# Optimization experiments

Hardware: AMD Instinct MI355X
Metric: run time of the kernel (lower is better)

The kernel has to match this reference:

```python
"""One inference step of a 1-layer hybrid streaming encoder (Griffin-style parallel branches).

Layer (per layer l < DEPTH):
  xn = RMSNorm(x)
  [x_rnn | x_pool | gate_logits] = xn @ w_in        (one combined input projection)
  branch A: causal depthwise conv (width 4) -> RG-LRU (block-diagonal gates, per-token scan)
  branch B: multi-scale causal trailing-mean pooling (windows 2,4,8,16 on 4 channel groups),
            minus the token, per-group linear map, per-channel scale
  merged = sigmoid(g_A) * (A @ w_br_lru) + sigmoid(g_B) * (B @ w_br_pool)
  x = x + merged @ w_out
  x = x + ConvFFN(RMSNorm(x))    (up-projection -> causal depthwise conv width 3 -> GeGLU -> down)
final RMSNorm.

Inputs:
  x_prompt (BATCH, SEQ, D_MODEL)           first SEQ frames of new streams (positions 0..SEQ-1)
  x_sample (DEC_BATCH, DEC_SEQ, D_MODEL)   next frames of running streams (positions PAST_LEN..)
  state_lru_h    (DEPTH, DEC_BATCH, D_RNN)                 RG-LRU hidden state
  state_lru_conv (DEPTH, DEC_BATCH, LRU_CONV-1, D_RNN)     last 3 RG-LRU conv input rows
  state_pool     (DEPTH, DEC_BATCH, POOL_HIST, D_POOL)     last 15 pooling input rows
  state_ffn_conv (DEPTH, DEC_BATCH, FFN_CONV-1, 2*D_FF)    last 2 up-projected FFN rows
  followed by the weights (leading DEPTH axis per layer, norm_final shared).
Output tuple:
  (y_prompt (BATCH, SEQ, D_MODEL), y_sample (DEC_BATCH, DEC_SEQ, D_MODEL),
   new_lru_h_prompt (DEPTH, BATCH, D_RNN), new_lru_conv_prompt (DEPTH, BATCH, 3, D_RNN),
   new_pool_prompt (DEPTH, BATCH, 15, D_POOL), new_ffn_conv_prompt (DEPTH, BATCH, 2, 2*D_FF),
   new_lru_h_sample (DEPTH, DEC_BATCH, D_RNN), new_lru_conv_sample (DEPTH, DEC_BATCH, 3, D_RNN),
   new_pool_sample (DEPTH, DEC_BATCH, 15, D_POOL), new_ffn_conv_sample (DEPTH, DEC_BATCH, 2, 2*D_FF))
"""
import jax, jax.numpy as jnp
from jax import lax

D_MODEL = 1024
BATCH = 8
SEQ = 4096
DEPTH = 1
DEC_BATCH = 16
DEC_SEQ = 16
PAST_LEN = 2048

D_RNN = D_MODEL
N_LRU_BLOCKS = 16
LRU_BLOCK = D_RNN // N_LRU_BLOCKS
LRU_CONV = 4
LRU_C = 8.0
D_POOL = D_MODEL
POOL_WINDOWS = (2, 4, 8, 16)
N_POOL_GROUPS = len(POOL_WINDOWS)
POOL_GROUP = D_POOL // N_POOL_GROUPS
POOL_HIST = max(POOL_WINDOWS) - 1
N_BRANCH = 2
D_IN = D_RNN + D_POOL + N_BRANCH * D_MODEL
D_FF = 3 * D_MODEL
FFN_CONV = 3
EPS = 1e-6


def rmsnorm(x, g):
    xf = x.astype(jnp.float32)
    y = xf * lax.rsqrt(jnp.mean(xf * xf, axis=-1, keepdims=True) + EPS)
    return (y * g.astype(jnp.float32)).astype(x.dtype)


def causal_dwconv(x, prev, w, b):
    width = w.shape[0]
    t_len = x.shape[1]
    buf = jnp.concatenate([prev.astype(x.dtype), x], axis=1)
    y = buf[:, 0:t_len] * w[0]
    for k in range(1, width):
        y = y + buf[:, k:k + t_len] * w[k]
    return y + b, buf[:, -(width - 1):]


def rg_lru(u, h0, w_a, b_a, w_x, b_x, lam):
    bsz, t_len, _ = u.shape
    ub = u.reshape(bsz, t_len, N_LRU_BLOCKS, LRU_BLOCK)
    r = jax.nn.sigmoid(jnp.einsum('btnc,ncd->btnd', ub, w_a).reshape(bsz, t_len, D_RNN) + b_a)
    i = jax.nn.sigmoid(jnp.einsum('btnc,ncd->btnd', ub, w_x).reshape(bsz, t_len, D_RNN) + b_x)
    log_a = (-LRU_C * r.astype(jnp.float32)) * jax.nn.softplus(-lam.astype(jnp.float32))
    a = jnp.exp(log_a)
    mult = jnp.sqrt(-jnp.expm1(2.0 * log_a))
    b = mult * (i * u).astype(jnp.float32)
    b = b.at[:, 0].add(a[:, 0] * h0.astype(jnp.float32))

    def combine(left, right):
        a1, b1 = left
        a2, b2 = right
        return a1 * a2, a2 * b1 + b2

    _, h = lax.associative_scan(combine, (a, b), axis=1)
    return h.astype(u.dtype), h[:, -1]


def multiscale_pool(p, prev, offset, w_pool, scale):
    bsz, t_len, _ = p.shape
    buf = jnp.concatenate([prev.astype(p.dtype), p], axis=1)
    buf_f = buf.astype(jnp.float32)
    cs = jnp.concatenate([jnp.zeros((bsz, 1, D_POOL), jnp.float32), jnp.cumsum(buf_f, axis=1)], axis=1)
    end = cs[:, POOL_HIST + 1:]
    pos = offset + jnp.arange(t_len)
    outs = []
    for g, w in enumerate(POOL_WINDOWS):
        sl = slice(g * POOL_GROUP, (g + 1) * POOL_GROUP)
        start = POOL_HIST + 1 - w
        s = end[..., sl] - cs[:, start:start + t_len, sl]
        cnt = jnp.minimum(pos + 1, w).astype(jnp.float32)[None, :, None]
        outs.append(s / cnt)
    pooled = (jnp.concatenate(outs, axis=-1) - p.astype(jnp.float32)).astype(p.dtype)
    pooled = pooled.reshape(bsz, t_len, N_POOL_GROUPS, POOL_GROUP)
    y = jnp.einsum('btgc,gcd->btgd', pooled, w_pool).reshape(bsz, t_len, D_POOL) * scale
    return y, buf[:, -POOL_HIST:]


def conv_ffn(xn, prev, w_up, w_conv, b_conv, w_down):
    h = xn @ w_up
    h, new_buf = causal_dwconv(h, prev, w_conv, b_conv)
    g, v = h[..., :D_FF], h[..., D_FF:]
    return (jax.nn.gelu(g) * v) @ w_down, new_buf


def trunk_layer(x, h0, lru_buf, pool_buf, ffn_buf, offset,
                norm_mix, w_in, conv_lru_w, conv_lru_b, w_ra, b_ra, w_ix, b_ix, lru_lambda,
                w_pool, pool_scale, w_br_lru, w_br_pool, w_out,
                norm_ffn, w_up, conv_ffn_w, conv_ffn_b, w_down):
    bsz, t_len, _ = x.shape
    xn = rmsnorm(x, norm_mix)
    z = xn @ w_in
    x_rnn = z[..., :D_RNN]
    x_pool = z[..., D_RNN:D_RNN + D_POOL]
    gate_logits = z[..., D_RNN + D_POOL:].reshape(bsz, t_len, N_BRANCH, D_MODEL)
    u, new_lru_buf = causal_dwconv(x_rnn, lru_buf, conv_lru_w, conv_lru_b)
    h, h_last = rg_lru(u, h0, w_ra, b_ra, w_ix, b_ix, lru_lambda)
    pp, new_pool_buf = multiscale_pool(x_pool, pool_buf, offset, w_pool, pool_scale)
    gates = jax.nn.sigmoid(gate_logits)
    merged = gates[:, :, 0] * (h @ w_br_lru) + gates[:, :, 1] * (pp @ w_br_pool)
    x = x + merged @ w_out
    f, new_ffn_buf = conv_ffn(rmsnorm(x, norm_ffn), ffn_buf, w_up, conv_ffn_w, conv_ffn_b, w_down)
    x = x + f
    return x, h_last, new_lru_buf, new_pool_buf, new_ffn_buf


def run_stack(x, st_h, st_lru, st_pool, st_ffn, offset, layer_w, norm_final):
    hs, lrus, pools, ffns = [], [], [], []
    for l in range(DEPTH):
        x, h_last, lb, pb, fb = trunk_layer(x, st_h[l], st_lru[l], st_pool[l], st_ffn[l], offset,
                                           *[w[l] for w in layer_w])
        hs.append(h_last)
        lrus.append(lb)
        pools.append(pb)
        ffns.append(fb)
    return (rmsnorm(x, norm_final), jnp.stack(hs), jnp.stack(lrus), jnp.stack(pools), jnp.stack(ffns))


def setup_inputs(seed: int = 0) -> dict:
    key = jax.random.key(seed)
    ks = jax.random.split(key, 32)

    def nrm(k, shape, scale):
        return jax.random.normal(k, shape, jnp.float32) * scale

    u_lam = jax.random.uniform(ks[12], (DEPTH, D_RNN), jnp.float32, 0.9, 0.999)
    return {
        'x_prompt': nrm(ks[0], (BATCH, SEQ, D_MODEL), 1.0),
        'x_sample': nrm(ks[1], (DEC_BATCH, DEC_SEQ, D_MODEL), 1.0),
        'state_lru_h': nrm(ks[2], (DEPTH, DEC_BATCH, D_RNN), 0.5),
        'state_lru_conv': nrm(ks[3], (DEPTH, DEC_BATCH, LRU_CONV - 1, D_RNN), 1.0),
        'state_pool': nrm(ks[4], (DEPTH, DEC_BATCH, POOL_HIST, D_POOL), 1.0),
        'state_ffn_conv': nrm(ks[5], (DEPTH, DEC_BATCH, FFN_CONV - 1, 2 * D_FF), 1.0),
        'norm_mix': 1.0 + nrm(ks[6], (DEPTH, D_MODEL), 0.02),
        'w_in': nrm(ks[7], (DEPTH, D_MODEL, D_IN), D_MODEL ** -0.5),
        'conv_lru_w': nrm(ks[8], (DEPTH, LRU_CONV, D_RNN), 0.5),
        'conv_lru_b': nrm(ks[9], (DEPTH, D_RNN), 0.02),
        'w_ra': nrm(ks[10], (DEPTH, N_LRU_BLOCKS, LRU_BLOCK, LRU_BLOCK), LRU_BLOCK ** -0.5),
        'b_ra': nrm(ks[11], (DEPTH, D_RNN), 0.02),
        'w_ix': nrm(ks[13], (DEPTH, N_LRU_BLOCKS, LRU_BLOCK, LRU_BLOCK), LRU_BLOCK ** -0.5),
        'b_ix': nrm(ks[14], (DEPTH, D_RNN), 0.02),
        'lru_lambda': jnp.log(u_lam) - jnp.log1p(-u_lam),
        'w_pool': nrm(ks[15], (DEPTH, N_POOL_GROUPS, POOL_GROUP, POOL_GROUP), POOL_GROUP ** -0.5),
        'pool_scale': 1.0 + nrm(ks[16], (DEPTH, D_POOL), 0.02),
        'w_br_lru': nrm(ks[17], (DEPTH, D_RNN, D_MODEL), D_RNN ** -0.5),
        'w_br_pool': nrm(ks[18], (DEPTH, D_POOL, D_MODEL), D_POOL ** -0.5),
        'w_out': nrm(ks[19], (DEPTH, D_MODEL, D_MODEL), D_MODEL ** -0.5),
        'norm_ffn': 1.0 + nrm(ks[20], (DEPTH, D_MODEL), 0.02),
        'w_up': nrm(ks[21], (DEPTH, D_MODEL, 2 * D_FF), D_MODEL ** -0.5),
        'conv_ffn_w': nrm(ks[22], (DEPTH, FFN_CONV, 2 * D_FF), 0.5),
        'conv_ffn_b': nrm(ks[23], (DEPTH, 2 * D_FF), 0.02),
        'w_down': nrm(ks[24], (DEPTH, D_FF, D_MODEL), D_FF ** -0.5),
        'norm_final': 1.0 + nrm(ks[25], (D_MODEL,), 0.02),
    }


def reference(x_prompt, x_sample, state_lru_h, state_lru_conv, state_pool, state_ffn_conv,
              norm_mix, w_in, conv_lru_w, conv_lru_b, w_ra, b_ra, w_ix, b_ix, lru_lambda,
              w_pool, pool_scale, w_br_lru, w_br_pool, w_out,
              norm_ffn, w_up, conv_ffn_w, conv_ffn_b, w_down, norm_final):
    layer_w = (norm_mix, w_in, conv_lru_w, conv_lru_b, w_ra, b_ra, w_ix, b_ix, lru_lambda,
               w_pool, pool_scale, w_br_lru, w_br_pool, w_out,
               norm_ffn, w_up, conv_ffn_w, conv_ffn_b, w_down)
    dt = x_prompt.dtype
    p_h0 = jnp.zeros((DEPTH, BATCH, D_RNN), jnp.float32)
    p_lru0 = jnp.zeros((DEPTH, BATCH, LRU_CONV - 1, D_RNN), dt)
    p_pool0 = jnp.zeros((DEPTH, BATCH, POOL_HIST, D_POOL), dt)
    p_ffn0 = jnp.zeros((DEPTH, BATCH, FFN_CONV - 1, 2 * D_FF), dt)
    y_prompt, p_h, p_lru, p_pool, p_ffn = run_stack(x_prompt, p_h0, p_lru0, p_pool0, p_ffn0, 0,
                                                    layer_w, norm_final)
    y_sample, s_h, s_lru, s_pool, s_ffn = run_stack(x_sample, state_lru_h, state_lru_conv, state_pool,
                                                    state_ffn_conv, PAST_LEN, layer_w, norm_final)
    return (y_prompt, y_sample, p_h, p_lru, p_pool, p_ffn, s_h, s_lru, s_pool, s_ffn)
```

## Files before the change

### kernel.hip

```cpp
#include <hip/hip_runtime.h>
#include <cstdio>
#include <cstdint>
#define MK_ONE_LAUNCH 1
namespace pg8 {
#define PG8_LAS __attribute__((address_space(3)))
typedef unsigned short bf16_t;
typedef short bf16x8 __attribute__((ext_vector_type(8)));
typedef float f32x4 __attribute__((ext_vector_type(4)));
typedef unsigned u32x4 __attribute__((ext_vector_type(4)));
typedef unsigned u32x2 __attribute__((ext_vector_type(2)));
constexpr int BM = 256, BK = 64, HALF = 128, HTB = HALF * BK * 2  , STAGE_BYTES = 8 * HTB, NXCD = 8, WGM = 8;

__host__ __device__ __forceinline__ int lds_byte(int r, int c) { const int st = (r >> 4) * 2 + (c >> 5), rr = r & 15, cc = c & 31, ob = rr * 64 + cc * 2; return st * 1024 + (ob ^ (((ob >> 9) & 1) << 5)); }
__host__ __device__ __forceinline__ void stage_rc(int b, int& R, int& C) { const int st = b / 1024, sb = b % 1024, swz = sb ^ (((sb >> 9) & 1) << 5); R = (st >> 1) * 16 + swz / 64; C = (st & 1) * 32 + (swz % 64) / 2; }
__host__ __device__ __forceinline__ int perm32(int rho) { const int n = rho >> 4, i = rho & 15; return 8 * (i >> 2) + 4 * n + (i & 3); }
__host__ __device__ __forceinline__ int amap_row(int R) { return 128 * (R >> 6) + 8 * (R & 15) + ((R >> 4) & 3); }

struct Unit { int pm, pn; };
struct Gemm { const bf16_t* A; const bf16_t* Bt; int K, lda, ldb; };

struct StaticOrder {
    int nM, nN, nwg, G, c;
    __host__ __device__ void init(int M, int N, int G_, int c_) { nM = M / BM; nN = N / BM; nwg = nM * nN; G = G_; c = c_; }
    __host__ __device__ bool next(int i, Unit& u) const {
// ... 288 lines not shown
        const unsigned old = xb_add(&bar[XB_XSUB(b.x)], 1u);
        const unsigned gen = old / nloc;
        if (old + 1u == (gen + 1u) * nloc) {
            __builtin_amdgcn_fence(__ATOMIC_RELEASE, "agent");
            asm volatile("s_waitcnt vmcnt(0)" ::: "memory");
            const unsigned og = xb_add(&bar[XB_TOP], 1u);
            const unsigned tg = og / nx;
            if (og + 1u == (tg + 1u) * nx) xb_add(&bar[XB_TOPGEN], 1u);
            else XB_SPIN(xb_ld(&bar[XB_TOPGEN]) == tg, bar);
            __builtin_amdgcn_fence(__ATOMIC_ACQUIRE, "agent");
            xb_add(&bar[XB_XGEN(b.x)], 1u);
            asm volatile("s_waitcnt vmcnt(0)" ::: "memory");
        } else {
            XB_SPIN(xb_ld(&bar[XB_XGEN(b.x)]) == gen, bar);
            __builtin_amdgcn_fence(__ATOMIC_ACQUIRE, "agent");
            asm volatile("s_waitcnt vmcnt(0)" ::: "memory");
        }
    }
    __syncthreads();
}

struct KP {
    const float* in[26];
    float* out; unsigned char* ws;
    int ph_lo, ph_hi;
};
enum { I_XP = 0, I_XS, I_STH, I_STLC, I_STPOOL, I_STFFN, I_NMIX, I_WIN, I_CLW, I_CLB, I_WRA, I_BRA, I_WIX, I_BIX, I_LAM, I_WPOOL, I_PSCALE, I_WBRL, I_WBRP, I_WOUT, I_NFFN, I_WUP, I_CFW, I_CFB, I_WDN, I_NFIN };

using pg8::Unit;
struct EpiZ {
    static constexpr bool PERM = true, AMAP = false, MID = false;
    bf16* ZR; bf16* G;
    template <int NA, int NB> __device__ __forceinline__ void run(f32x4 (&acc)[NA][NB][4][2], const Unit& u, int rowoff, int coloff, int wr, int wc, int fr, int fq) const {
        const int row0 = u.pm * 256 + rowoff + wr * 64 + fr; const bool gate = u.pn >= 8;
        bf16* base = gate ? G : ZR; const int col0 = (u.pn & 7) * 256 + coloff + wc * 32 + 8 * fq;
#pragma unroll
        for (int ai = 0; ai < NA; ++ai)
#pragma unroll
            for (int m = 0; m < 4; ++m) { bf16* rowp = base + (size_t)(row0 + ai * 128 + m * 16) * 2048 + col0;
#pragma unroll
                for (int bj = 0; bj < NB; ++bj) { f32x4 v0 = acc[ai][bj][m][0], v1 = acc[ai][bj][m][1];
                    if (gate) {
#pragma unroll
                        for (int j = 0; j < 4; ++j) { v0[j] = sigmoidf_fast(v0[j]); v1[j] = sigmoidf_fast(v1[j]); } }
                    v4u w; w.x = pg8::cvt_pk_bf16(v0[0], v0[1]); w.y = pg8::cvt_pk_bf16(v0[2], v0[3]); w.z = pg8::cvt_pk_bf16(v1[0], v1[1]); w.w = pg8::cvt_pk_bf16(v1[2], v1[3]);
                    *(v4u*)(rowp + bj * 128) = w; } }
    }
};
struct EpiBr {
    static constexpr bool PERM = true, AMAP = false, MID = true;
    const bf16* G; bf16* MG;
    template <int NA, int NB> __device__ __forceinline__ void mid(f32x4 (&acc)[NA][NB][4][2], const Unit& u, int rowoff, int coloff, int wr, int wc, int fr, int fq) const {
        int pm_ = u.pm, pn_ = u.pn; asm volatile("" : "+s"(pm_), "+s"(pn_));
        const int row0 = pm_ * 256 + rowoff + wr * 64 + fr, col0 = pn_ * 256 + coloff + wc * 32 + 8 * fq;
#pragma unroll
        for (int ai = 0; ai < NA; ++ai)
#pragma unroll
            for (int m = 0; m < 4; ++m) { const size_t row = (size_t)(row0 + ai * 128 + m * 16);
#pragma unroll
                for (int bj = 0; bj < NB; ++bj) { const int col = col0 + bj * 128;
                    const v4u ga = *(const v4u*)(G + row * 2048 + col), gb = *(const v4u*)(G + row * 2048 + 1024 + col);
                    const float a_[8] = {bflo(ga.x), bfhi(ga.x), bflo(ga.y), bfhi(ga.y), bflo(ga.z), bfhi(ga.z), bflo(ga.w), bfhi(ga.w)};
                    const float b_[8] = {bflo(gb.x), bfhi(gb.x), bflo(gb.y), bfhi(gb.y), bflo(gb.z), bfhi(gb.z), bflo(gb.w), bfhi(gb.w)};
#pragma unroll
                    for (int e = 0; e < 4; ++e) { acc[ai][bj][m][0][e] *= a_[e] * __builtin_amdgcn_rcpf(fmaxf(b_[e], 1e-30f)); acc[ai][bj][m][1][e] *= a_[4 + e] * __builtin_amdgcn_rcpf(fmaxf(b_[4 + e], 1e-30f)); } } }
    }
    template <int NA, int NB> __device__ __forceinline__ void run(f32x4 (&acc)[NA][NB][4][2], const Unit& u, int rowoff, int coloff, int wr, int wc, int fr, int fq) const {
        const int row0 = u.pm * 256 + rowoff + wr * 64 + fr, col0 = u.pn * 256 + coloff + wc * 32 + 8 * fq;
#pragma unroll
        for (int ai = 0; ai < NA; ++ai)
#pragma unroll
            for (int m = 0; m < 4; ++m) { const size_t row = (size_t)(row0 + ai * 128 + m * 16);
#pragma unroll
                for (int bj = 0; bj < NB; ++bj) { const int col = col0 + bj * 128;
                    const v4u gw = *(const v4u*)(G + row * 2048 + 1024 + col);
                    const f32x4 g0 = {bflo(gw.x), bfhi(gw.x), bflo(gw.y), bfhi(gw.y)}, g1 = {bflo(gw.z), bfhi(gw.z), bflo(gw.w), bfhi(gw.w)};
                    const f32x4 v0 = acc[ai][bj][m][0] * g0, v1 = acc[ai][bj][m][1] * g1;
                    v4u w; w.x = pg8::cvt_pk_bf16(v0[0], v0[1]); w.y = pg8::cvt_pk_bf16(v0[2], v0[3]); w.z = pg8::cvt_pk_bf16(v1[0], v1[1]); w.w = pg8::cvt_pk_bf16(v1[2], v1[3]);
                    *(v4u*)(MG + row * 1024 + col) = w; } }
    }
};
template <bool DOWN> struct EpiRes {
    static constexpr bool PERM = true, AMAP = false, MID = false;
    const float* xp; const float* xs; float* Y; bf16* X1B; float* SSQ;
    template <int NA, int NB> __device__ __forceinline__ void run(f32x4 (&acc)[NA][NB][4][2], const Unit& u, int rowoff, int coloff, int wr, int wc, int fr, int fq) const {
        const int row0 = u.pm * 256 + rowoff + wr * 64 + fr, col0 = u.pn * 256 + coloff + wc * 32 + 8 * fq;
        const float* xb = (u.pm < STILE ? xp : xs - (size_t)MP * DM);
#pragma unroll
        for (int ai = 0; ai < NA; ++ai)
#pragma unroll
            for (int m = 0; m < 4; ++m) { const size_t row = (size_t)(row0 + ai * 128 + m * 16);
#pragma unroll
                for (int bj = 0; bj < NB; ++bj) { const size_t off = row * 1024 + col0 + bj * 128; f32x4 v0, v1;
                    if (!DOWN) { v0 = acc[ai][bj][m][0] + *(const f32x4*)(xb + off); v1 = acc[ai][bj][m][1] + *(const f32x4*)(xb + off + 4); }
                    else { const v4u w = *(const v4u*)(X1B + off); v0 = acc[ai][bj][m][0] + (f32x4){bflo(w.x), bfhi(w.x), bflo(w.y), bfhi(w.y)}; v1 = acc[ai][bj][m][1] + (f32x4){bflo(w.z), bfhi(w.z), bflo(w.w), bfhi(w.w)}; }
                    float s = (v0[0] * v0[0] + v0[1] * v0[1]) + (v0[2] * v0[2] + v0[3] * v0[3]) + (v1[0] * v1[0] + v1[1] * v1[1]) + (v1[2] * v1[2] + v1[3] * v1[3]);
                    if (!DOWN) { v4u w; w.x = pg8::cvt_pk_bf16(v0[0], v0[1]); w.y = pg8::cvt_pk_bf16(v0[2], v0[3]); w.z = pg8::cvt_pk_bf16(v1[0], v1[1]); w.w = pg8::cvt_pk_bf16(v1[2], v1[3]);
                        *(v4u*)(X1B + off) = w; }
                    else { *(f32x4*)(Y + off) = v0; *(f32x4*)(Y + off + 4) = v1; }
                    s += __shfl_xor(s, 16); s += __shfl_xor(s, 32);
                    if (fq == 0) SSQ[row * 32 + u.pn * 8 + ((coloff >> 7) + bj) * 4 + wc] = s; } }
    }
};
__device__ __forceinline__ float row_rs(const float* SSQ, size_t row) {
    const f32x4* q = (const f32x4*)(SSQ + row * 32); float s = 0.f;
#pragma unroll
    for (int k = 0; k < 8; ++k) { const f32x4 a = q[k]; s += (a[0] + a[1]) + (a[2] + a[3]); }
    return 1.0f / sqrtf(s * (1.f / DM) + EPS);
}
struct EpiFinal {
    static constexpr bool PERM = true, AMAP = false, MID = false;
    float* Y; const bf16* X1B; const float* gf; float* XS; unsigned* cnt; unsigned* tmo; LAS unsigned char* lx;
    template <int NA, int NB> __device__ __forceinline__ void run(f32x4 (&acc)[NA][NB][4][2], const Unit& u, int rowoff, int coloff, int wr, int wc, int fr, int fq) const {
        LAS float* P = (LAS float*)(lx + RS_OFF); LAS float* S = P + 2048;
        int tid = threadIdx.x, pm_ = u.pm, pn_ = u.pn, fr_ = fr, fq_ = fq, wr_ = wr, wc_ = wc;
        asm volatile("" : "+v"(tid), "+s"(pm_), "+s"(pn_), "+v"(fr_), "+v"(fq_), "+s"(wr_), "+s"(wc_));
        const int wid = tid >> 6, lane = tid & 63;
        const int lrow0 = rowoff + wr_ * 64 + fr_, col0 = pn_ * 256 + coloff + wc_ * 32 + 8 * fq_, bj0 = coloff >> 7;
#pragma unroll
        for (int ai = 0; ai < NA; ++ai)
#pragma unroll
            for (int m = 0; m < 4; ++m) { const int lrow = lrow0 + ai * 128 + m * 16; const size_t row = (size_t)pm_ * 256 + lrow;
#pragma unroll
                for (int bj = 0; bj < NB; ++bj) { const size_t off = row * 1024 + col0 + bj * 128;
                    { const v4u w = *(const v4u*)(X1B + off); acc[ai][bj][m][0] += (f32x4){bflo(w.x), bfhi(w.x), bflo(w.y), bfhi(w.y)}; acc[ai][bj][m][1] += (f32x4){bflo(w.z), bfhi(w.z), bflo(w.w), bfhi(w.w)}; }
                    const f32x4 v0 = acc[ai][bj][m][0], v1 = acc[ai][bj][m][1];
                    float s = (v0[0] * v0[0] + v0[1] * v0[1]) + (v0[2] * v0[2] + v0[3] * v0[3]) + (v1[0] * v1[0] + v1[1] * v1[1]) + (v1[2] * v1[2] + v1[3] * v1[3]);
                    s += __shfl_xor(s, 16); s += __shfl_xor(s, 32);
                    if (fq_ == 0) P[lrow * 8 + (bj0 + bj) * 4 + wc_] = s; } }
        asm volatile("s_waitcnt lgkmcnt(0)" ::: "memory"); __builtin_amdgcn_s_barrier(); asm volatile("" ::: "memory");
        constexpr int RPW = (NA == 2) ? 32 : 16;
        const int nslot = (NA == 2) ? 4 : 8, slot = (NA == 2) ? pn_ : 2 * pn_ + bj0;
        const int prow = rowoff + wid * RPW + (lane & (RPW - 1));
        float* xs = XS + (size_t)pm_ * 2048;
        if (lane < RPW) { const LAS float* pp = P + prow * 8 + (NA == 2 ? 0 : bj0 * 4); float t = (pp[0] + pp[1]) + (pp[2] + pp[3]); if (NA == 2) t += (pp[4] + pp[5]) + (pp[6] + pp[7]);
            __hip_atomic_store(xs + slot * 256 + prow, t, __ATOMIC_RELAXED, __HIP_MEMORY_SCOPE_AGENT); }
        asm volatile("s_waitcnt vmcnt(0)" ::: "memory");
        unsigned* c = cnt + 32 * ((NA == 2) ? pm_ : (STILE + (rowoff >> 7)));
        if (lane == 0) __hip_atomic_fetch_add(c, 1u, __ATOMIC_RELAXED, __HIP_MEMORY_SCOPE_AGENT);
        if (wid == 0) { const unsigned want = 8u * (unsigned)nslot; unsigned sp = 0;
            while ((unsigned)__builtin_amdgcn_readfirstlane(__hip_atomic_load(c, __ATOMIC_RELAXED, __HIP_MEMORY_SCOPE_AGENT)) < want) {
// ... 143 lines not shown
                    const f32x4 c = bb + w0 * p2 + w1 * p1 + w2 * hq;
                    p2 = p1; p1 = hq;
                    if (bj == 0) gc[q] = c;
                    else { f32x4 a;
#pragma unroll
                        for (int e = 0; e < 4; ++e) a[e] = gelu_tanh(gc[q][e]) * c[e];
                        v2u w; w.x = pg8::cvt_pk_bf16(a[0], a[1]); w.y = pg8::cvt_pk_bf16(a[2], a[3]);
                        *(v2u*)(ap + (size_t)q * astr + 4 * n) = w; }
                }
            }
        }
        LDS_WAIT();
    }
};
template <class RowMap>
__device__ __forceinline__ void p0_transpose_item(const float* W, int ldw, int k0, int n0, bf16* WT, size_t ldt, int kcol0, RowMap drow, const float* kscale, LAS float* scr, int lane) {
    float tv[32];
#pragma unroll
    for (int i = 0; i < 32; ++i) { const int kk = 2 * i + (lane >> 5); tv[i] = W[(size_t)(k0 + kk) * ldw + n0 + (lane & 31)]; }
    if (kscale) {
#pragma unroll
        for (int i = 0; i < 32; ++i) tv[i] *= kscale[k0 + 2 * i + (lane >> 5)]; }
#pragma unroll
    for (int i = 0; i < 32; ++i) scr[(2 * i + (lane >> 5)) * 33 + (lane & 31)] = tv[i];
    LDS_WAIT(); asm volatile("" ::: "memory");
    const int c = lane & 7;
#pragma unroll
    for (int j = 0; j < 4; ++j) { const int n = (lane >> 3) + 8 * j; const LAS float* s = scr + (8 * c) * 33 + n;
        v4u o; o.x = pk2(s[0 * 33], s[1 * 33]); o.y = pk2(s[2 * 33], s[3 * 33]); o.z = pk2(s[4 * 33], s[5 * 33]); o.w = pk2(s[6 * 33], s[7 * 33]);
        *(v4u*)(WT + (size_t)drow(n0 + n) * ldt + kcol0 + k0 + 8 * c) = o; }
    LDS_WAIT(); asm volatile("" ::: "memory");
}
struct RowId { __device__ __forceinline__ int operator()(int n) const { return n; } };
struct RowUp { __device__ __forceinline__ int operator()(int n) const { const int half = n >= DFF ? 1 : 0, c = n - half * DFF; return (c >> 7) * 256 + half * 128 + (c & 127); } };

__device__ __forceinline__ void p0_prologue(const KP& p, LAS unsigned char* lds, int vcu, int G, int wave, int lane) {
    LAS float* scr = (LAS float*)(lds + wave * 16384);
    const int gw = vcu * NWAVES + wave, NGW = G * NWAVES;
    unsigned char* ws = p.ws;
    bf16* Win_t = (bf16*)(ws + WS_WIN); bf16* Wg_t = (bf16*)(ws + WS_WG); bf16* Wbp_t = (bf16*)(ws + WS_WBP); bf16* Wpool_b = (bf16*)(ws + WS_WPOOL);
    constexpr int I_IN = (DM / 64) * (DIN / 32), I_SQ = (DM / 64) * (DM / 32), I_G = 32 * 2, I_PC = 4 * 256 * 256 / 512;
    constexpr int NITEMS = I_IN + I_SQ + I_G + I_PC;
    for (int it = gw; it < NITEMS; it += NGW) {
        int r = it;
        if (r < I_IN) { const int nblk = DIN / 32; p0_transpose_item(p.in[I_WIN], DIN, 64 * (r / nblk), 32 * (r % nblk), Win_t, DM, 0, RowId(), nullptr, scr, lane); continue; } r -= I_IN;
        if (r < I_SQ) { const int nblk = DM / 32; p0_transpose_item(p.in[I_WBRP], DM, 64 * (r / nblk), 32 * (r % nblk), Wbp_t, DM, 0, RowId(), p.in[I_PSCALE], scr, lane); continue; } r -= I_SQ;
        if (r < I_G) { const int mat = r >> 1, nb = r & 1; const float* W = (mat < 16 ? p.in[I_WRA] : p.in[I_WIX]) + (size_t)(mat & 15) * 4096;
          p0_transpose_item(W, 64, 0, 32 * nb, Wg_t + (size_t)mat * 4096, 64, 0, RowId(), nullptr, scr, lane); continue; } r -= I_G;
        { const float* s = p.in[I_WPOOL] + (size_t)r * 512 + lane * 8; const f32x4 a = *(const f32x4*)s, b = *(const f32x4*)(s + 4);
          v4u o; o.x = pk2(a[0], a[1]); o.y = pk2(a[2], a[3]); o.z = pk2(b[0], b[1]); o.w = pk2(b[2], b[3]); *(v4u*)(Wpool_b + (size_t)r * 512 + lane * 8) = o; }
    }
    {
        bf16* XN = (bf16*)(ws + WS_R0); const float* g1 = p.in[I_NMIX];
        f32x4 gv[4];
#pragma unroll
        for (int j = 0; j < 4; ++j) gv[j] = *((const f32x4*)g1 + lane + 64 * j);
        for (int m0 = gw; m0 < M; m0 += 4 * NGW) {
            f32x4 v[4][4]; float s[4];
#pragma unroll
            for (int r = 0; r < 4; ++r) { const int m = m0 + r * NGW; s[r] = 0.f;
                if (m < M) { const float* xrow = m < MP ? p.in[I_XP] + (size_t)m * DM : p.in[I_XS] + (size_t)(m - MP) * DM; const f32x4* xr = (const f32x4*)xrow + lane;
#pragma unroll
                    for (int j = 0; j < 4; ++j) v[r][j] = xr[64 * j]; } }
#pragma unroll
            for (int r = 0; r < 4; ++r) { const int m = m0 + r * NGW;
                if (m < M) {
#pragma unroll
                    for (int j = 0; j < 4; ++j) s[r] += (v[r][j][0] * v[r][j][0] + v[r][j][1] * v[r][j][1]) + (v[r][j][2] * v[r][j][2] + v[r][j][3] * v[r][j][3]);
                    const float rstd = 1.0f / sqrtf(wave_sum(s[r]) * (1.f / DM) + EPS);
                    v2u* o8 = (v2u*)(XN + (size_t)m * DM) + lane;
#pragma unroll
                    for (int j = 0; j < 4; ++j) { const f32x4 y = v[r][j] * rstd * gv[j]; v2u o; o.x = pk2(y[0], y[1]); o.y = pk2(y[2], y[3]); o8[64 * j] = o; } } }
        }
    }
}
__device__ __forceinline__ void p1_weights(const KP& p, LAS unsigned char* lds, int gw, int NGW, int wave, int lane) {
    LAS float* scr = (LAS float*)(lds + wave * 16384);
    unsigned char* ws = p.ws;
// ... 333 lines not shown
    __syncthreads();
#pragma unroll
    for (int k = 0; k < 2; ++k) { const int idx = tid + k * (NWAVES * 64), vec = idx >> 8, col = idx & 255, oc = (col >> 7) * DFF + 128 * pn + (col & 127);
        CWL[idx] = vec < 3 ? p.in[I_CFW][(size_t)vec * DUP + oc] : p.in[I_CFB][oc]; }
    if (MODE != 2) for (int i = tid; i < cnt * 256; i += NWAVES * 64) RS[i] = row_rs(SSQ, (size_t)pm0 * 256 + i);
    ES[tid] = 0.f;
    __syncthreads();
}

__device__ __forceinline__ void strip_fix(const KP& p, int gtid, int gthreads) {
    const float* HA = (const float*)(p.ws + WS_HA); const float* HB = (const float*)(p.ws + WS_HB); bf16* ACT = (bf16*)(p.ws + WS_R2);
    const float* cw = p.in[I_CFW]; const float* cb = p.in[I_CFB];
    for (int i = gtid; i < 32 * 24 * 128; i += gthreads) {
        const int c = i & 127, sp = i >> 7, pn = sp % 24, sr = sp / 24;
        if ((sr & 3) == 0) continue;
        const float* ha = HA + (size_t)sp * 512; const float* hb = HB + (size_t)sp * 512;
        float hg[4], hv[4];
        hg[0] = ha[c]; hg[1] = ha[256 + c]; hg[2] = hb[c]; hg[3] = hb[256 + c];
        hv[0] = ha[128 + c]; hv[1] = ha[384 + c]; hv[2] = hb[128 + c]; hv[3] = hb[384 + c];
        const int og = 128 * pn + c, ov = DFF + og;
        const float g0 = cw[og], g1 = cw[DUP + og], g2 = cw[2 * DUP + og], gb = cb[og], v0 = cw[ov], v1 = cw[DUP + ov], v2 = cw[2 * DUP + ov], vb = cb[ov];
#pragma unroll
        for (int t = 0; t < 2; ++t) { const float cg = gb + g0 * hg[t] + g1 * hg[t + 1] + g2 * hg[t + 2], cv = vb + v0 * hv[t] + v1 * hv[t + 1] + v2 * hv[t + 2];
            ACT[((size_t)sr * 1024 + t) * DFF + og] = (bf16)f2bf(gelu_tanh(cg) * cv); }
    }
}

__device__ __forceinline__ void final_norm(const KP& p, int gw, int NGW, int lane) {
    const float* SSQ2 = (const float*)(p.ws + WS_SSQ2); const float* gf = p.in[I_NFIN];
    f32x4 gv[4];
#pragma unroll
    for (int j = 0; j < 4; ++j) gv[j] = *((const f32x4*)gf + lane + 64 * j);
    for (int m = gw; m < M; m += NGW) {
        const float sv = (lane < 32) ? SSQ2[(size_t)m * 32 + lane] : 0.f;
        const float rstd = 1.0f / sqrtf(wave_sum(sv) * (1.f / DM) + EPS);
        f32x4* yr = (f32x4*)(p.out + OFF_Y + (size_t)m * DM) + lane;
#pragma unroll
        for (int j = 0; j < 4; ++j) { const f32x4 v = yr[64 * j]; yr[64 * j] = v * rstd * gv[j]; }
    }
}
#ifndef MK_ONE_LAUNCH
#define MK_ONE_LAUNCH 1
#endif
#ifndef PG8_SP2
#define PG8_SP2 true
#endif
#ifndef PG8_ALIGN
#define PG8_ALIGN true
#endif
#ifndef FUSE_FINAL
#define FUSE_FINAL 1
#endif
constexpr int N_PHASES = 11;
__global__ void __launch_bounds__(NWAVES * 64, 2) mk_fwd(KP p) {
    extern __shared__ __attribute__((aligned(16))) unsigned char lds_raw[];
    LAS unsigned char* lds = (LAS unsigned char*)lds_raw;
    const int tid = threadIdx.x, lane = tid & 63, wave = __builtin_amdgcn_readfirstlane(tid >> 6);
    const int G = gridDim.x, bx = blockIdx.x, vcu = (G % 8 == 0) ? (bx % 8) * (G / 8) + bx / 8 : bx;
    volatile LAS unsigned* MISC = (volatile LAS unsigned*)(lds + MISC_OFF);
    if (tid < 32) MISC[tid] = 0u;
    __syncthreads();
    unsigned* ctl = (unsigned*)(p.ws + WS_CTL);
    const int lo = p.ph_lo, hi = p.ph_hi;
    XcdBarrier bar; bar.bar = ctl + CW_BAR; bar.x = 0; bar.st = MISC + 8;
    if (hi - lo > 1) bar = xcd_barrier_post(ctl + CW_BAR, MISC + 8);
#ifndef PH_MASK
#define PH_MASK 0xfff
#endif
#define IN(k) (((PH_MASK >> (k)) & 1) && lo <= (k) && (k) < hi)
#ifndef REP_MASK
#define REP_MASK 0
#endif
#define PH(k) if (IN(k)) for (int rep_ = 0; rep_ <= ((REP_MASK >> (k)) & 1); ++rep_)
#define REPBAR() do { if (rep_) xcd_barrier(bar); } while (0)
#define SEAM(k) do { if (IN(k) && IN((k) + 1)) xcd_barrier(bar); } while (0)
    unsigned char* ws = p.ws;
    bf16* XN = (bf16*)(ws + WS_R0); bf16* MG = (bf16*)(ws + WS_R0); bf16* ZR = (bf16*)(ws + WS_R1); bf16* XG2 = (bf16*)(ws + WS_R1);
    bf16* GT = (bf16*)(ws + WS_R2); bf16* HP = (bf16*)(ws + WS_R3); bf16* ACT = (bf16*)(ws + WS_R2);
    bf16* Win_t = (bf16*)(ws + WS_WIN); bf16* Wcat_t = (bf16*)(ws + WS_WCAT); bf16* Wout_t = (bf16*)(ws + WS_WOUT); bf16* Wup_t = (bf16*)(ws + WS_WUP); bf16* Wdn_t = (bf16*)(ws + WS_WDN);
    float* SSQ = (float*)(ws + WS_SSQ); float* SSQ2 = (float*)(ws + WS_SSQ2);
    float* Y = p.out + OFF_Y;

    PH(0) { REPBAR(); p0_prologue(p, lds, vcu, G, wave, lane); }
    SEAM(0);
    PH(1) { REPBAR();
        pg8::Gemm g{XN, Win_t, DM, DM, DM}; pg8::StaticOrder S; S.init(MP, DIN, G, bx);
        EpiZ E{ZR, GT};
        const bool wfirst = (G > 64) && bx >= 64 && (bx & 1);
        for (int su = bx; su < 64; su += G) pg8::sub_gemm<1>(lds, g, STILE, su >> 2, (su >> 1) & 1, su & 1, E);
        if (wfirst) { p1_weights(p, lds, (bx - 64) * NWAVES + wave, (G - 64) * NWAVES, wave, lane); __syncthreads(); }
        pg8::gemm_phase<EpiZ, pg8::StaticOrder, PG8_ALIGN, PG8_SP2>(lds, g, S, E);
        if (G > 64) { if (bx >= 64 && !wfirst) p1_weights(p, lds, (bx - 64) * NWAVES + wave, (G - 64) * NWAVES, wave, lane); } else p1_weights(p, lds, bx * NWAVES + wave, G * NWAVES, wave, lane);
    }
    SEAM(1);
    PH(2) { REPBAR();
        state_copy(p, bx * NWAVES * 64 + tid, G * NWAVES * 64);
        for (int su = bx; su < 64; su += G) {
            const int g_ = su >> 4, q = su & 15; pg8::Gemm gw_{(const bf16*)(ws + WS_WBP) + 256 * g_, (const bf16*)(ws + WS_WPOOL) + (size_t)g_ * 65536, 256, DM, 256};
            EpiW EW{Wcat_t + 1024 + 256 * g_}; pg8::sub_gemm<1>(lds, gw_, q >> 2, 0, (q >> 1) & 1, q & 1, EW); }
        const bool pool_first = ((bx >> 3) & 1) != 0;
        if (pool_first) { for (int L = bx; L < 4 * 2 * STILE; L += G) { const int g_ = L / (2 * STILE), r = L % (2 * STILE); pool_half(p, lds, r >> 1, g_, r & 1, tid); } }
        for (int t = bx; t < NBATCH * 32; t += G) lru_task(p, lds, t >> 5, (t >> 1) & 15, t & 1, tid, lane, wave);
        for (int L = bx; L < 16 + 4; L += G) {
            if (L < 16) lru_unit<true>(p, lds, STILE, L, tid, lane, wave);
            else pool_unit(p, STILE, L - 16, tid);
        }
        if (!pool_first) { for (int L = bx; L < 4 * 2 * STILE; L += G) { const int g_ = L / (2 * STILE), r = L % (2 * STILE); pool_half(p, lds, r >> 1, g_, r & 1, tid); } }
    }
    if (IN(2) && IN(4)) xcd_barrier(bar);
    PH(4) { REPBAR();
        pg8::Gemm g{HP, Wcat_t, 2048, 2048, 2048}; pg8::StaticOrder S; S.init(MP, DM, G, bx);
        EpiBr E{GT, MG};
        pg8::gemm_phase<EpiBr, pg8::StaticOrder, PG8_ALIGN, PG8_SP2>(lds, g, S, E);
        for (int su = bx; su < 16; su += G) pg8::sub_gemm<1>(lds, g, STILE, su >> 2, (su >> 1) & 1, su & 1, E);
    }
    if (IN(4) && IN(6)) xcd_barrier(bar);
    PH(6) { REPBAR();
        pg8::Gemm g{MG, Wout_t, DM, DM, DM}; pg8::StaticOrder S; S.init(MP, DM, G, bx);
        EpiRes<false> E{p.in[I_XP], p.in[I_XS], Y, XG2, SSQ};
        pg8::gemm_phase<EpiRes<false>, pg8::StaticOrder, PG8_ALIGN, PG8_SP2>(lds, g, S, E);
        for (int su = bx; su < 16; su += G) pg8::sub_gemm<1>(lds, g, STILE, su >> 2, (su >> 1) & 1, su & 1, E);
    }
    SEAM(6);
    PH(7) { REPBAR();
        pg8::Gemm g{XG2, Wup_t, DM, DM, DM};
        { EpiUpS ES{ACT, p.in[I_CFW], p.in[I_CFB], p.in[I_STFFN], p.out + OFF_FCS, SSQ};
          for (int su = bx; su < 48; su += G) pg8::sub_gemm<2>(lds, g, STILE, su >> 1, su & 1, 0, ES); }
        for (int sidx = vcu; sidx < 768; sidx += G) {
            const int rg = sidx >> 8, v = sidx & 255, x = v >> 5, w = v & 31, pm0 = 4 * (4 * x + (w >> 3)), pn = 8 * rg + (w & 7);
            strip_pre(p, lds, pm0, pn, 4, tid, lane, wave);
            pg8::StripOrder S{pm0, pn, 4};
            EpiUp E{ACT, p.in[I_CFW], p.in[I_CFB], p.in[I_STFFN], p.out + OFF_FCP, p.out + OFF_FCS, lds, pm0, nullptr, (float*)(ws + WS_HA), (float*)(ws + WS_HB)};
            pg8::gemm_phase<EpiUp, pg8::StripOrder, true, PG8_SP2>(lds, g, S, E);
        }
    }
    SEAM(7);
    PH(8) { REPBAR(); strip_fix(p, bx * NWAVES * 64 + tid, G * NWAVES * 64); }
    SEAM(8);
    const bool fuse_final = (G == 256) && FUSE_FINAL;
    PH(9) { REPBAR();
        pg8::Gemm g{ACT, Wdn_t, DFF, DFF, DFF}; pg8::StaticOrder S; S.init(MP, DM, G, bx);
        if (fuse_final) {
            EpiFinal E{Y, XG2, p.in[I_NFIN], SSQ2, ctl + CW_PANEL, ctl + CW_BAR + XB_TMO, lds};
            pg8::gemm_phase<EpiFinal, pg8::StaticOrder, true  , PG8_SP2>(lds, g, S, E);
            for (int su = bx; su < 16; su += G) pg8::sub_gemm<1>(lds, g, STILE, su >> 2, (su >> 1) & 1, su & 1, E);
        } else {
            EpiRes<true> E{nullptr, nullptr, Y, XG2, SSQ2};
            pg8::gemm_phase<EpiRes<true>, pg8::StaticOrder, PG8_ALIGN, PG8_SP2>(lds, g, S, E);
            for (int su = bx; su < 16; su += G) pg8::sub_gemm<1>(lds, g, STILE, su >> 2, (su >> 1) & 1, su & 1, E);
        }
    }
#ifndef EXP
#define EXP 0
#endif
#if EXP != 0
    if (lo == 11) {
#if EXP == 1
        pg8::Gemm g{XG2, Wup_t, DM, DM, DM};
        for (int sidx = vcu; sidx < 768; sidx += G) {
            const int rg = sidx >> 8, v = sidx & 255, x = v >> 5, w = v & 31, pm0 = 4 * (4 * x + (w >> 3)), pn = 8 * rg + (w & 7);
            pg8::StripOrder S{pm0, pn, 4}; EpiNull<true> E;
            pg8::gemm_phase<EpiNull<true>, pg8::StripOrder, true, PG8_SP2>(lds, g, S, E);
        }
#elif EXP == 2
        pg8::Gemm g{XN, Win_t, DM, DM, DM}; pg8::StaticOrder S; S.init(MP, DIN, G, bx); EpiNull<false> E;
        pg8::gemm_phase<EpiNull<false>, pg8::StaticOrder, PG8_ALIGN, PG8_SP2>(lds, g, S, E);
#elif EXP == 3
        pg8::Gemm g{XG2, Wup_t, DM, DM, DM}; pg8::StaticOrder S; S.init(MP, DUP, G, bx); EpiNull<true> E;
        pg8::gemm_phase<EpiNull<true>, pg8::StaticOrder, true, PG8_SP2>(lds, g, S, E);
#elif EXP == 5
        pg8::Gemm g{XN, Win_t, DM, DM, DM}; pg8::StaticOrder S; S.init(MP, DIN, G, bx); EpiZScratch E{HP + (size_t)bx * 65536};
        pg8::gemm_phase<EpiZScratch, pg8::StaticOrder, PG8_ALIGN, PG8_SP2>(lds, g, S, E);
#elif EXP == 6
        pg8::Gemm g{XG2, Wup_t, DM, DM, DM};
        for (int sidx = vcu; sidx < 768; sidx += G) {
            const int rg = sidx >> 8, v = sidx & 255, x = v >> 5, w = v & 31, pm0 = 4 * (4 * x + (w >> 3)), pn = 8 * rg + (w & 7);
            strip_pre(p, lds, pm0, pn, 4, tid, lane, wave);
            pg8::StripOrder S{pm0, pn, 4};
            EpiUp E{ACT, p.in[I_CFW], p.in[I_CFB], p.in[I_STFFN], p.out + OFF_FCP, p.out + OFF_FCS, lds, pm0, HP + (size_t)bx * 256 * 128, nullptr, nullptr};
            pg8::gemm_phase<EpiUp, pg8::StripOrder, true, PG8_SP2>(lds, g, S, E);
        }
// ... 71 lines not shown
```

Before: 1.332 ms.

## Precompute gate ratio in input-projection epilogue and reduce row sum-of-squares in LDS

```diff
diff --git a/kernel.hip b/kernel.hip
--- a/kernel.hip
+++ b/kernel.hip
@@ -344,19 +344,33 @@
     static constexpr bool PERM = true, AMAP = false, MID = false;
     bf16* ZR; bf16* G;
     template <int NA, int NB> __device__ __forceinline__ void run(f32x4 (&acc)[NA][NB][4][2], const Unit& u, int rowoff, int coloff, int wr, int wc, int fr, int fq) const {
-        const int row0 = u.pm * 256 + rowoff + wr * 64 + fr; const bool gate = u.pn >= 8;
-        bf16* base = gate ? G : ZR; const int col0 = (u.pn & 7) * 256 + coloff + wc * 32 + 8 * fq;
-#pragma unroll
-        for (int ai = 0; ai < NA; ++ai)
-#pragma unroll
-            for (int m = 0; m < 4; ++m) { bf16* rowp = base + (size_t)(row0 + ai * 128 + m * 16) * 2048 + col0;
-#pragma unroll
-                for (int bj = 0; bj < NB; ++bj) { f32x4 v0 = acc[ai][bj][m][0], v1 = acc[ai][bj][m][1];
-                    if (gate) {
-#pragma unroll
-                        for (int j = 0; j < 4; ++j) { v0[j] = sigmoidf_fast(v0[j]); v1[j] = sigmoidf_fast(v1[j]); } }
-                    v4u w; w.x = pg8::cvt_pk_bf16(v0[0], v0[1]); w.y = pg8::cvt_pk_bf16(v0[2], v0[3]); w.z = pg8::cvt_pk_bf16(v1[0], v1[1]); w.w = pg8::cvt_pk_bf16(v1[2], v1[3]);
-                    *(v4u*)(rowp + bj * 128) = w; } }
+        const int row0 = u.pm * 256 + rowoff + wr * 64 + fr;
+        if (u.pn < 8) {
+            const int col0 = u.pn * 256 + coloff + wc * 32 + 8 * fq;
+#pragma unroll
+            for (int ai = 0; ai < NA; ++ai)
+#pragma unroll
+                for (int m = 0; m < 4; ++m) { bf16* rowp = ZR + (size_t)(row0 + ai * 128 + m * 16) * 2048 + col0;
+#pragma unroll
+                    for (int bj = 0; bj < NB; ++bj) { const f32x4 v0 = acc[ai][bj][m][0], v1 = acc[ai][bj][m][1];
+                        v4u w; w.x = pg8::cvt_pk_bf16(v0[0], v0[1]); w.y = pg8::cvt_pk_bf16(v0[2], v0[3]); w.z = pg8::cvt_pk_bf16(v1[0], v1[1]); w.w = pg8::cvt_pk_bf16(v1[2], v1[3]);
+                        *(v4u*)(rowp + bj * 128) = w; } }
+        } else if constexpr (NB == 2) {
+            const int col0 = (u.pn - 8) * 128 + wc * 32 + 8 * fq;
+#pragma unroll
+            for (int ai = 0; ai < NA; ++ai)
+#pragma unroll
+                for (int m = 0; m < 4; ++m) { bf16* rowp = G + (size_t)(row0 + ai * 128 + m * 16) * 2048 + col0; f32x4 r[2], b[2];
+#pragma unroll
+                    for (int n = 0; n < 2; ++n)
+#pragma unroll
+                        for (int e = 0; e < 4; ++e) { const float ea = __builtin_amdgcn_exp2f(-1.4426950408889634f * acc[ai][0][m][n][e]), eb = __builtin_amdgcn_exp2f(-1.4426950408889634f * acc[ai][1][m][n][e]);
+                            b[n][e] = __builtin_amdgcn_rcpf(1.0f + eb); r[n][e] = fminf((1.0f + eb) * __builtin_amdgcn_rcpf(1.0f + ea), 3.0e38f); }
+                    v4u w; w.x = pg8::cvt_pk_bf16(r[0][0], r[0][1]); w.y = pg8::cvt_pk_bf16(r[0][2], r[0][3]); w.z = pg8::cvt_pk_bf16(r[1][0], r[1][1]); w.w = pg8::cvt_pk_bf16(r[1][2], r[1][3]);
+                    *(v4u*)rowp = w;
+                    w.x = pg8::cvt_pk_bf16(b[0][0], b[0][1]); w.y = pg8::cvt_pk_bf16(b[0][2], b[0][3]); w.z = pg8::cvt_pk_bf16(b[1][0], b[1][1]); w.w = pg8::cvt_pk_bf16(b[1][2], b[1][3]);
+                    *(v4u*)(rowp + 1024) = w; }
+        }
     }
 };
 struct EpiBr {
@@ -371,11 +385,8 @@
             for (int m = 0; m < 4; ++m) { const size_t row = (size_t)(row0 + ai * 128 + m * 16);
 #pragma unroll
                 for (int bj = 0; bj < NB; ++bj) { const int col = col0 + bj * 128;
-                    const v4u ga = *(const v4u*)(G + row * 2048 + col), gb = *(const v4u*)(G + row * 2048 + 1024 + col);
-                    const float a_[8] = {bflo(ga.x), bfhi(ga.x), bflo(ga.y), bfhi(ga.y), bflo(ga.z), bfhi(ga.z), bflo(ga.w), bfhi(ga.w)};
-                    const float b_[8] = {bflo(gb.x), bfhi(gb.x), bflo(gb.y), bfhi(gb.y), bflo(gb.z), bfhi(gb.z), bflo(gb.w), bfhi(gb.w)};
-#pragma unroll
-                    for (int e = 0; e < 4; ++e) { acc[ai][bj][m][0][e] *= a_[e] * __builtin_amdgcn_rcpf(fmaxf(b_[e], 1e-30f)); acc[ai][bj][m][1][e] *= a_[4 + e] * __builtin_amdgcn_rcpf(fmaxf(b_[4 + e], 1e-30f)); } } }
+                    const v4u ga = *(const v4u*)(G + row * 2048 + col);
+                    acc[ai][bj][m][0] *= (f32x4){bflo(ga.x), bfhi(ga.x), bflo(ga.y), bfhi(ga.y)}; acc[ai][bj][m][1] *= (f32x4){bflo(ga.z), bfhi(ga.z), bflo(ga.w), bfhi(ga.w)}; } }
     }
     template <int NA, int NB> __device__ __forceinline__ void run(f32x4 (&acc)[NA][NB][4][2], const Unit& u, int rowoff, int coloff, int wr, int wc, int fr, int fq) const {
         const int row0 = u.pm * 256 + rowoff + wr * 64 + fr, col0 = u.pn * 256 + coloff + wc * 32 + 8 * fq;
@@ -394,14 +405,17 @@
 };
 template <bool DOWN> struct EpiRes {
     static constexpr bool PERM = true, AMAP = false, MID = false;
-    const float* xp; const float* xs; float* Y; bf16* X1B; float* SSQ;
+    const float* xp; const float* xs; float* Y; bf16* X1B; float* SSQ; LAS unsigned char* lx;
     template <int NA, int NB> __device__ __forceinline__ void run(f32x4 (&acc)[NA][NB][4][2], const Unit& u, int rowoff, int coloff, int wr, int wc, int fr, int fq) const {
-        const int row0 = u.pm * 256 + rowoff + wr * 64 + fr, col0 = u.pn * 256 + coloff + wc * 32 + 8 * fq;
-        const float* xb = (u.pm < STILE ? xp : xs - (size_t)MP * DM);
+        int pm_ = u.pm, pn_ = u.pn, fr_ = fr, fq_ = fq, wr_ = wr, wc_ = wc, tid = threadIdx.x;
+        asm volatile("" : "+s"(pm_), "+s"(pn_), "+v"(fr_), "+v"(fq_), "+s"(wr_), "+s"(wc_), "+v"(tid));
+        LAS float* P = (LAS float*)(lx + RS_OFF);
+        const int lrow0 = rowoff + wr_ * 64 + fr_, col0 = pn_ * 256 + coloff + wc_ * 32 + 8 * fq_, bj0 = coloff >> 7;
+        const float* xb = (pm_ < STILE ? xp : xs - (size_t)MP * DM);
 #pragma unroll
         for (int ai = 0; ai < NA; ++ai)
 #pragma unroll
-            for (int m = 0; m < 4; ++m) { const size_t row = (size_t)(row0 + ai * 128 + m * 16);
+            for (int m = 0; m < 4; ++m) { const int lrow = lrow0 + ai * 128 + m * 16; const size_t row = (size_t)pm_ * 256 + lrow;
 #pragma unroll
                 for (int bj = 0; bj < NB; ++bj) { const size_t off = row * 1024 + col0 + bj * 128; f32x4 v0, v1;
                     if (!DOWN) { v0 = acc[ai][bj][m][0] + *(const f32x4*)(xb + off); v1 = acc[ai][bj][m][1] + *(const f32x4*)(xb + off + 4); }
@@ -411,14 +425,16 @@
                         *(v4u*)(X1B + off) = w; }
                     else { *(f32x4*)(Y + off) = v0; *(f32x4*)(Y + off + 4) = v1; }
                     s += __shfl_xor(s, 16); s += __shfl_xor(s, 32);
-                    if (fq == 0) SSQ[row * 32 + u.pn * 8 + ((coloff >> 7) + bj) * 4 + wc] = s; } }
+                    if (fq_ == 0) P[lrow * 8 + (bj0 + bj) * 4 + wc_] = s; } }
+        asm volatile("s_waitcnt lgkmcnt(0)" ::: "memory"); __builtin_amdgcn_s_barrier(); asm volatile("" ::: "memory");
+        if (tid < NA * 128) { const int lrow = rowoff + tid; const LAS f32x4* pp = (const LAS f32x4*)(P + lrow * 8); float* d = SSQ + ((size_t)pm_ * 256 + lrow) * 8 + pn_ * 2;
+            if (NA == 2) { const f32x4 a = pp[0], b = pp[1]; d[0] = (a[0] + a[1]) + (a[2] + a[3]); d[1] = (b[0] + b[1]) + (b[2] + b[3]); }
+            else { const f32x4 a = pp[bj0]; d[bj0] = (a[0] + a[1]) + (a[2] + a[3]); } }
     }
 };
 __device__ __forceinline__ float row_rs(const float* SSQ, size_t row) {
-    const f32x4* q = (const f32x4*)(SSQ + row * 32); float s = 0.f;
-#pragma unroll
-    for (int k = 0; k < 8; ++k) { const f32x4 a = q[k]; s += (a[0] + a[1]) + (a[2] + a[3]); }
-    return 1.0f / sqrtf(s * (1.f / DM) + EPS);
+    const f32x4* q = (const f32x4*)(SSQ + row * 8); const f32x4 a = q[0], b = q[1];
+    return 1.0f / sqrtf((((a[0] + a[1]) + (a[2] + a[3])) + ((b[0] + b[1]) + (b[2] + b[3]))) * (1.f / DM) + EPS);
 }
 struct EpiFinal {
     static constexpr bool PERM = true, AMAP = false, MID = false;
@@ -628,6 +644,7 @@
     LDS_WAIT(); asm volatile("" ::: "memory");
 }
 struct RowId { __device__ __forceinline__ int operator()(int n) const { return n; } };
+struct RowGate { __device__ __forceinline__ int operator()(int n) const { if (n < 2048) return n; const int c = n - 2048, br = c >> 10, cc = c & 1023; return 2048 + (cc >> 7) * 256 + br * 128 + (cc & 127); } };
 struct RowUp { __device__ __forceinline__ int operator()(int n) const { const int half = n >= DFF ? 1 : 0, c = n - half * DFF; return (c >> 7) * 256 + half * 128 + (c & 127); } };
 
 __device__ __forceinline__ void p0_prologue(const KP& p, LAS unsigned char* lds, int vcu, int G, int wave, int lane) {
@@ -639,7 +656,7 @@
     constexpr int NITEMS = I_IN + I_SQ + I_G + I_PC;
     for (int it = gw; it < NITEMS; it += NGW) {
         int r = it;
-        if (r < I_IN) { const int nblk = DIN / 32; p0_transpose_item(p.in[I_WIN], DIN, 64 * (r / nblk), 32 * (r % nblk), Win_t, DM, 0, RowId(), nullptr, scr, lane); continue; } r -= I_IN;
+        if (r < I_IN) { const int nblk = DIN / 32; p0_transpose_item(p.in[I_WIN], DIN, 64 * (r / nblk), 32 * (r % nblk), Win_t, DM, 0, RowGate(), nullptr, scr, lane); continue; } r -= I_IN;
         if (r < I_SQ) { const int nblk = DM / 32; p0_transpose_item(p.in[I_WBRP], DM, 64 * (r / nblk), 32 * (r % nblk), Wbp_t, DM, 0, RowId(), p.in[I_PSCALE], scr, lane); continue; } r -= I_SQ;
         if (r < I_G) { const int mat = r >> 1, nb = r & 1; const float* W = (mat < 16 ? p.in[I_WRA] : p.in[I_WIX]) + (size_t)(mat & 15) * 4096;
           p0_transpose_item(W, 64, 0, 32 * nb, Wg_t + (size_t)mat * 4096, 64, 0, RowId(), nullptr, scr, lane); continue; } r -= I_G;
@@ -1039,7 +1056,7 @@
 #pragma unroll
     for (int j = 0; j < 4; ++j) gv[j] = *((const f32x4*)gf + lane + 64 * j);
     for (int m = gw; m < M; m += NGW) {
-        const float sv = (lane < 32) ? SSQ2[(size_t)m * 32 + lane] : 0.f;
+        const float sv = (lane < 8) ? SSQ2[(size_t)m * 8 + lane] : 0.f;
         const float rstd = 1.0f / sqrtf(wave_sum(sv) * (1.f / DM) + EPS);
         f32x4* yr = (f32x4*)(p.out + OFF_Y + (size_t)m * DM) + lane;
 #pragma unroll
@@ -1094,7 +1111,7 @@
         pg8::Gemm g{XN, Win_t, DM, DM, DM}; pg8::StaticOrder S; S.init(MP, DIN, G, bx);
         EpiZ E{ZR, GT};
         const bool wfirst = (G > 64) && bx >= 64 && (bx & 1);
-        for (int su = bx; su < 64; su += G) pg8::sub_gemm<1>(lds, g, STILE, su >> 2, (su >> 1) & 1, su & 1, E);
+        for (int su = bx; su < 48; su += G) { if (su < 32) pg8::sub_gemm<1>(lds, g, STILE, su >> 2, (su >> 1) & 1, su & 1, E); else pg8::sub_gemm<2>(lds, g, STILE, 8 + ((su - 32) >> 1), su & 1, 0, E); }
         if (wfirst) { p1_weights(p, lds, (bx - 64) * NWAVES + wave, (G - 64) * NWAVES, wave, lane); __syncthreads(); }
         pg8::gemm_phase<EpiZ, pg8::StaticOrder, PG8_ALIGN, PG8_SP2>(lds, g, S, E);
         if (G > 64) { if (bx >= 64 && !wfirst) p1_weights(p, lds, (bx - 64) * NWAVES + wave, (G - 64) * NWAVES, wave, lane); } else p1_weights(p, lds, bx * NWAVES + wave, G * NWAVES, wave, lane);
@@ -1124,8 +1141,8 @@
     if (IN(4) && IN(6)) xcd_barrier(bar);
     PH(6) { REPBAR();
         pg8::Gemm g{MG, Wout_t, DM, DM, DM}; pg8::StaticOrder S; S.init(MP, DM, G, bx);
-        EpiRes<false> E{p.in[I_XP], p.in[I_XS], Y, XG2, SSQ};
-        pg8::gemm_phase<EpiRes<false>, pg8::StaticOrder, PG8_ALIGN, PG8_SP2>(lds, g, S, E);
+        EpiRes<false> E{p.in[I_XP], p.in[I_XS], Y, XG2, SSQ, lds};
+        pg8::gemm_phase<EpiRes<false>, pg8::StaticOrder, true  , PG8_SP2>(lds, g, S, E);
         for (int su = bx; su < 16; su += G) pg8::sub_gemm<1>(lds, g, STILE, su >> 2, (su >> 1) & 1, su & 1, E);
     }
     SEAM(6);
@@ -1152,8 +1169,8 @@
             pg8::gemm_phase<EpiFinal, pg8::StaticOrder, true  , PG8_SP2>(lds, g, S, E);
             for (int su = bx; su < 16; su += G) pg8::sub_gemm<1>(lds, g, STILE, su >> 2, (su >> 1) & 1, su & 1, E);
         } else {
-            EpiRes<true> E{nullptr, nullptr, Y, XG2, SSQ2};
-            pg8::gemm_phase<EpiRes<true>, pg8::StaticOrder, PG8_ALIGN, PG8_SP2>(lds, g, S, E);
+            EpiRes<true> E{nullptr, nullptr, Y, XG2, SSQ2, lds};
+            pg8::gemm_phase<EpiRes<true>, pg8::StaticOrder, true, PG8_SP2>(lds, g, S, E);
             for (int su = bx; su < 16; su += G) pg8::sub_gemm<1>(lds, g, STILE, su >> 2, (su >> 1) & 1, su & 1, E);
         }
     }
```

Result: no change. 1.311 ms (-1.6%).
